# Performance work log

Measured on AMD Instinct MI355X. Metric: run time of the kernel, lower is better.

The kernel has to match this reference:

```python
import math
import jax
import jax.numpy as jnp
from jax import lax
import numpy as np


D_MODEL = 2048
BATCH = 4
SEQ = 4096
DEPTH = 2

GRID_W = 64
CTX_LEN = 256
EPS = 1e-6
N_AB = (DEPTH + 1) // 2
N_CD = DEPTH // 2
D_FF = 4 * D_MODEL

RWKV_HEADS = 16
RWKV_HD = 64
RWKV_W = RWKV_HEADS * RWKV_HD
DECAY_LORA = 96
AAA_LORA = 96
GATE_LORA = 256
RWKV_COLS = 3 * RWKV_W + DECAY_LORA + AAA_LORA + GATE_LORA
GN_EPS = 64e-5

S5_W = 1024
S5_P = 16
S5_G = S5_W // S5_P
S5_N = 64
AB_IN = RWKV_COLS + S5_W
AB_MIX = RWKV_W + S5_W

SSD_HEADS = 32
SSD_HD = 64
SSD_W = SSD_HEADS * SSD_HD
SSD_GROUPS = 4
SSD_N = 128
SSD_CHUNK = 128
CONV_W = 5
XBC_W = SSD_W + 2 * SSD_GROUPS * SSD_N

ATT_HEADS = 16
KV_HEADS = 4
ATT_HD = 64
ATT_Q_W = ATT_HEADS * ATT_HD
ATT_KV_W = KV_HEADS * ATT_HD
WINDOW = 128
ATT_BLOCK = 128
ROPE_BASE = 10000.0

CD_IN = SSD_W + XBC_W + 2 * SSD_HEADS + ATT_Q_W + 2 * ATT_KV_W
CD_MIX = SSD_W + ATT_Q_W


def rmsnorm(x, g):
    xf = x.astype(jnp.float32)
    xf = xf * lax.rsqrt(jnp.mean(xf * xf, axis=-1, keepdims=True) + EPS)
    return xf.astype(x.dtype) * g


def modulate(h, shift, scale):
    return h * (1 + scale) + shift


def squared_relu_mlp(h, w1, w2):
    return jnp.square(jax.nn.relu(h @ w1)) @ w2


def token_shift(h, mu):
    prev = jnp.pad(h[:, :-1], ((0, 0), (1, 0), (0, 0)))
    nxt = jnp.pad(h[:, 1:], ((0, 0), (0, 1), (0, 0)))
    return h + mu[0] * (prev - h) + mu[1] * (nxt - h)


def dwconv_centred(h, w, b):
    pad = w.shape[0] // 2
    y = lax.conv_general_dilated(h, w[:, None, :], window_strides=(1,), padding=((pad, pad),),
                                 dimension_numbers=('NWC', 'WIO', 'NWC'), feature_group_count=h.shape[-1])
    return y + b


def rwkv7_scan(S0, r, w, k, v, kk, a, reverse):
    def step(S, inp):
        r_t, w_t, k_t, v_t, kk_t, a_t = inp
        s_kk = jnp.einsum('bhvk,bhk->bhv', S, kk_t)
        S = (S * w_t[:, :, None, :] - s_kk[..., None] * (kk_t * a_t)[:, :, None, :]
             + v_t[..., None] * k_t[:, :, None, :])
        return S, jnp.einsum('bhvk,bhk->bhv', S, r_t)
    xs = tuple(jnp.moveaxis(t, 1, 0) for t in (r, w, k, v, kk, a))
    S_fin, ys = lax.scan(step, S0, xs, reverse=reverse)
    return S_fin, jnp.moveaxis(ys, 0, 1)


def rwkv7_mix(p, S0, w0, w_up, a0, a_up, g_up, k_k, k_a, r_k, ln_g, ln_b):
    Bsz, L, _ = p.shape
    W = RWKV_W
    r, k, v, xw, xa, xg = jnp.split(p, [W, 2 * W, 3 * W, 3 * W + DECAY_LORA, 3 * W + DECAY_LORA + AAA_LORA], axis=-1)
    heads = lambda t: t.reshape(Bsz, L, RWKV_HEADS, RWKV_HD)
    g = jax.nn.sigmoid(xg) @ g_up
    kk = heads(k * k_k).astype(jnp.float32)
    kk = (kk / jnp.maximum(jnp.sqrt(jnp.sum(kk * kk, axis=-1, keepdims=True)), 1e-12)).astype(p.dtype)
    rh, vh = heads(r), heads(v)
    y = jnp.zeros_like(rh)
    bonus = jnp.zeros_like(rh)
    finals = []
    for d in range(2):
        w_log = -jax.nn.softplus(-(w0[d] + jnp.tanh(xw) @ w_up[d])) - 0.5
        decay = jnp.exp(-jnp.exp(w_log))
        a = jax.nn.sigmoid(a0[d] + xa @ a_up[d])
        kd = heads(k * (1 + (a - 1) * k_a))
        S_fin, yd = rwkv7_scan(S0[d], rh, heads(decay), kd, vh, kk, heads(a), reverse=(d == 1))
        y = y + yd
        bonus = bonus + jnp.sum(rh * kd * r_k, axis=-1, keepdims=True) * vh
        finals.append(S_fin)
    yf = y.astype(jnp.float32)
    mean = jnp.mean(yf, axis=-1, keepdims=True)
    var = jnp.mean(jnp.square(yf - mean), axis=-1, keepdims=True)
    yn = ((yf - mean) * lax.rsqrt(var + GN_EPS)).astype(p.dtype).reshape(Bsz, L, W)
    out = (yn * ln_g + ln_b + bonus.reshape(Bsz, L, W)) * g
    return out, (finals[0], finals[1])


def _cplx_combine(e1, e2):
    a1r, a1i, b1r, b1i = e1
    a2r, a2i, b2r, b2i = e2
    return (a2r * a1r - a2i * a1i, a2r * a1i + a2i * a1r,
            a2r * b1r - a2i * b1i + b2r, a2r * b1i + a2i * b1r + b2i)


def s5_scan(ug, A_re, A_im, log_dt, B_re, B_im, h0, reverse):
    lam_re = jnp.minimum(A_re, -1e-4)
    dt = jnp.exp(log_dt)[:, None]
    mag = jnp.exp(lam_re * dt)
    ab_re, ab_im = mag * jnp.cos(A_im * dt), mag * jnp.sin(A_im * dt)
    den = lam_re * lam_re + A_im * A_im
    f_re = ((ab_re - 1) * lam_re + ab_im * A_im) / den
    f_im = (ab_im * lam_re - (ab_re - 1) * A_im) / den
    bb_re = f_re[..., None] * B_re - f_im[..., None] * B_im
    bb_im = f_re[..., None] * B_im + f_im[..., None] * B_re
    if reverse:
        ug = jnp.flip(ug, 1)
    bu_re = jnp.einsum('blgp,gnp->blgn', ug, bb_re)
    bu_im = jnp.einsum('blgp,gnp->blgn', ug, bb_im)
    h0_re, h0_im = h0
    bu_re = bu_re.at[:, 0].add(ab_re * h0_re - ab_im * h0_im)
    bu_im = bu_im.at[:, 0].add(ab_re * h0_im + ab_im * h0_re)
    a_re = jnp.broadcast_to(ab_re, bu_re.shape)
    a_im = jnp.broadcast_to(ab_im, bu_im.shape)
    _, _, h_re, h_im = lax.associative_scan(_cplx_combine, (a_re, a_im, bu_re, bu_im), axis=1)
    final = (h_re[:, -1], h_im[:, -1])
    if reverse:
        h_re, h_im = jnp.flip(h_re, 1), jnp.flip(h_im, 1)
    return h_re, h_im, final


def s5_mix(u, h0, A_re, A_im, log_dt, B_re, B_im, C_re, C_im, D_skip, glu_w, glu_b):
    Bsz, L, _ = u.shape
    ug = u.reshape(Bsz, L, S5_G, S5_P)
    y = D_skip * u
    finals = []
    for d in range(2):
        h_re, h_im, fin = s5_scan(ug, A_re[d], A_im[d], log_dt[d], B_re[d], B_im[d], h0[d], reverse=(d == 1))
        yd = jnp.einsum('blgn,gpn->blgp', h_re, C_re[d]) - jnp.einsum('blgn,gpn->blgp', h_im, C_im[d])
        y = y + yd.reshape(Bsz, L, S5_W)
        finals.append(fin)
    y = jax.nn.gelu(y)
    y = y * jax.nn.sigmoid(y @ glu_w + glu_b)
    return y, (finals[0], finals[1])


def ssd_chunked(x, dt, A, Bm, Cm, h0):
    Bsz, L, H, P = x.shape
    G, N = Bm.shape[2], Bm.shape[3]
    R = H // G
    Q = SSD_CHUNK
    nc = L // Q
    xc = x.reshape(Bsz, nc, Q, G, R, P)
    dtc = dt.reshape(Bsz, nc, Q, G, R)
    Bc = Bm.reshape(Bsz, nc, Q, G, N)
    Cc = Cm.reshape(Bsz, nc, Q, G, N)
    A_cum = jnp.cumsum(dtc * A.reshape(G, R), axis=2)
    lower = jnp.tril(jnp.ones((Q, Q), dtype=bool))
    seg = A_cum[:, :, :, None] - A_cum[:, :, None, :]
    decay_ls = jnp.exp(jnp.where(lower[None, None, :, :, None, None], seg, -jnp.inf))
    cb = jnp.einsum('bclgn,bcsgn->bclsg', Cc, Bc)
    w_ls = cb[..., None] * decay_ls * dtc[:, :, None]
    y_diag = jnp.einsum('bclsgr,bcsgrp->bclgrp', w_ls, xc)
    to_end = jnp.exp(A_cum[:, :, -1:] - A_cum) * dtc
    states = jnp.einsum('bcsgn,bcsgr,bcsgrp->bcgrpn', Bc, to_end, xc)
    chunk_decay = jnp.exp(A_cum[:, :, -1])

    def step(h, inp):
        st, dec = inp
        return h * dec[..., None, None] + st, h

    h_fin, h_in = lax.scan(step, h0.reshape(Bsz, G, R, P, N),
                           (jnp.moveaxis(states, 1, 0), jnp.moveaxis(chunk_decay, 1, 0)))
    h_in = jnp.moveaxis(h_in, 0, 1)
    y_off = jnp.einsum('bclgn,bcgrpn,bclgr->bclgrp', Cc, h_in, jnp.exp(A_cum))
    return (y_diag + y_off).reshape(Bsz, L, H, P), h_fin.reshape(Bsz, H, P, N)


def ssd_mix(z, xbc, dt_raw, h0f, h0b, conv_w, conv_b, A_log, dt_bias, D_skip, norm_g):
    Bsz, L, _ = z.shape
    xbc = jax.nn.silu(dwconv_centred(xbc, conv_w, conv_b))
    xs, Bm, Cm = jnp.split(xbc, [SSD_W, SSD_W + SSD_GROUPS * SSD_N], axis=-1)
    xh = xs.reshape(Bsz, L, SSD_HEADS, SSD_HD)
    Bm = Bm.reshape(Bsz, L, SSD_GROUPS, SSD_N)
    Cm = Cm.reshape(Bsz, L, SSD_GROUPS, SSD_N)
    dt = jax.nn.softplus(dt_raw.reshape(Bsz, L, 2, SSD_HEADS) + dt_bias)
    A = -jnp.exp(A_log)
    flip = lambda t: jnp.flip(t, 1)
    y_f, hf = ssd_chunked(xh, dt[:, :, 0], A[0], Bm, Cm, h0f)
    y_b, hb = ssd_chunked(flip(xh), flip(dt[:, :, 1]), A[1], flip(Bm), flip(Cm), h0b)
    y = y_f + flip(y_b) + D_skip[:, None] * xh
    y = y.reshape(Bsz, L, SSD_W) * jax.nn.silu(z)
    yg = y.reshape(Bsz, L, SSD_GROUPS, SSD_W // SSD_GROUPS).astype(jnp.float32)
    yg = yg * lax.rsqrt(jnp.mean(yg * yg, axis=-1, keepdims=True) + EPS)
    return yg.reshape(Bsz, L, SSD_W).astype(z.dtype) * norm_g, hf, hb


def axial_rope_tables(rows):
    nf = ATT_HD // 4
    inv_freq = ROPE_BASE ** (-jnp.arange(nf, dtype=jnp.float32) / nf)
    row_id = jnp.repeat(jnp.arange(rows, dtype=jnp.float32), GRID_W)
    col_id = jnp.tile(jnp.arange(GRID_W, dtype=jnp.float32), rows)
    ang = jnp.stack([row_id[:, None] * inv_freq, col_id[:, None] * inv_freq], axis=1)
    return jnp.cos(ang), jnp.sin(ang)


def apply_rope(x, cos, sin):
    Bsz, L, H, D = x.shape
    xr = x.reshape(Bsz, L, H, 2, 2, D // 4)
    x1, x2 = xr[..., 0, :], xr[..., 1, :]
    c = cos[None, :, None].astype(x.dtype)
    s = sin[None, :, None].astype(x.dtype)
# ... rest of the reference not shown
```

## Files before the change

### kernel.hip

```cpp
#include <hip/hip_runtime.h>
#include <hip/hip_cooperative_groups.h>
#include <cstdio>
namespace cg = cooperative_groups;

typedef unsigned short u16;
using bf16x8 = __attribute__((ext_vector_type(8))) short;
using f32x4 = __attribute__((ext_vector_type(4))) float;
#define DEVI __device__ __forceinline__

constexpr int NB = 4, SEQ = 4096, CL = 256, LT = SEQ + CL, T = NB * LT, D = 2048, DFF = 8192;
constexpr int AB_IN = 4544, AB_INP = 4608, CD_IN = 6720, CD_INP = 6912;
constexpr int NTH = 512, NWV = 8;
constexpr int RCOLS = 3520;

constexpr size_t al256(size_t x) { return (x + 255) & ~(size_t)255; }
constexpr size_t OFF_MOD = 0;
constexpr size_t OFF_CX = al256(OFF_MOD + 2 * 5 * 12288 * 4);
constexpr size_t OFF_RK = al256(OFF_CX + (size_t)NB * CL * D * 4);
constexpr size_t OFF_DT = al256(OFF_RK + (size_t)2 * T * 16 * 4);
constexpr size_t OFF_S5E = al256(OFF_DT + (size_t)2 * T * 32 * 4);
constexpr size_t OFF_W16 = al256(OFF_S5E + (size_t)NB * 64 * 2 * 68 * 128 * 4);
constexpr size_t W_W1 = 0, W_W2 = 33554432, W_L = 67108864;
constexpr size_t W0_IN = W_L, W0_OUT = W0_IN + (size_t)AB_INP * D * 2, W0_LORA = W0_OUT + (size_t)D * D * 2,
                 W0_GLU = W0_LORA + (size_t)5120 * 512 * 2;
// ... 77 lines not shown
}
DEVI const float* inrow_ptr(const Params& p, int row) {
  int b = row / LT, pos = row - b * LT;
  return pos < CL ? p.ctx + (size_t)(b * CL + pos) * D : p.x + (size_t)(b * SEQ + pos - CL) * D;
}
DEVI int dirpos(int d, int j) { return d == 0 ? j : (j < CL ? CL - 1 - j : LT + CL - 1 - j); }
DEVI const float* mod_ptr(const Params& p, int layer, int row, int idx) {
  int b = row / LT, pos = row - b * LT;
  int r = pos < CL ? 4 : b;
  return (const float*)(p.ws + OFF_MOD) + (size_t)(layer * 5 + r) * 12288 + idx * 2048;
}

DEVI void tjob(const float* __restrict__ src, u16* __restrict__ dst, int K, int N, int Npad, int& t, int& off, int nb,
               char* smem) {
  float* sm = (float*)smem;
  int kt = (K + 63) / 64, nt = Npad / 256, ntiles = kt * nt;
  int tid = threadIdx.x;
  while (t < off + ntiles) {
    int lt = t - off;
    int tk = lt % kt, tn = lt / kt;
    int k0 = tk * 64, n0 = tn * 256;
    float4 v[8];
#pragma unroll
    for (int i = 0; i < 8; ++i) {
      int idx = i * 512 + tid;
      int kk = idx >> 6, c4 = idx & 63;
      v[i] = make_float4(0.f, 0.f, 0.f, 0.f);
      if (k0 + kk < K && n0 + c4 * 4 < N) v[i] = *(const float4*)(src + (size_t)(k0 + kk) * N + n0 + c4 * 4);
    }
    __syncthreads();
#pragma unroll
    for (int i = 0; i < 8; ++i) {
      int idx = i * 512 + tid;
      int kk = idx >> 6, c4 = idx & 63;
      float* d = sm + kk * 257 + c4 * 4;
      d[0] = v[i].x; d[1] = v[i].y; d[2] = v[i].z; d[3] = v[i].w;
    }
    __syncthreads();
#pragma unroll
    for (int i = 0; i < 4; ++i) {
      int gidx = i * 512 + tid;
      int nl = gidx >> 3, kg = gidx & 7;
      if (k0 + kg * 8 < K) {
        unsigned w[4];
#pragma unroll
        for (int j = 0; j < 4; ++j) w[j] = pack2(sm[(kg * 8 + 2 * j) * 257 + nl], sm[(kg * 8 + 2 * j + 1) * 257 + nl]);
        *(uint4*)(dst + (size_t)(n0 + nl) * K + k0 + kg * 8) = make_uint4(w[0], w[1], w[2], w[3]);
      }
    }
    t += nb;
  }
  off += ntiles;
}

DEVI void lora_w_job(const Params& p, u16* dst, int bid, int nb) {
  for (int it = bid * NTH + threadIdx.x; it < 5120 * 64; it += nb * NTH) {
    int n = it % 5120, kg = it / 5120;
    int blk = n >> 10, nn = n & 1023;
    unsigned w[4];
#pragma unroll
    for (int j = 0; j < 4; ++j) {
      float v[2];
#pragma unroll
      for (int e = 0; e < 2; ++e) {
        int k = kg * 8 + j * 2 + e;
        float x = 0.f;
        if (blk < 2) { if (k < 96) x = p.rwkv_w_up[((size_t)blk * 96 + k) * 1024 + nn]; }
        else if (blk < 4) { if (k >= 96 && k < 192) x = p.rwkv_a_up[((size_t)(blk - 2) * 96 + (k - 96)) * 1024 + nn]; }
        else { if (k >= 192 && k < 448) x = p.rwkv_g_up[(size_t)(k - 192) * 1024 + nn]; }
        v[e] = x;
      }
      w[j] = pack2(v[0], v[1]);
    }
    *(uint4*)(dst + (size_t)n * 512 + kg * 8) = make_uint4(w[0], w[1], w[2], w[3]);
  }
}

DEVI void ph_convert(const Params& p, int layer, int bid, int nb, char* smem) {
  char* w16 = p.ws + OFF_W16;
  int t = bid, off = 0;
  tjob(p.mlp_w1 + (size_t)layer * D * DFF, (u16*)(w16 + W_W1), D, DFF, DFF, t, off, nb, smem);
  tjob(p.mlp_w2 + (size_t)layer * D * DFF, (u16*)(w16 + W_W2), DFF, D, D, t, off, nb, smem);
  if (layer == 0) {
    tjob(p.ab_w_in, (u16*)(w16 + W0_IN), D, AB_IN, AB_INP, t, off, nb, smem);
    tjob(p.ab_w_out, (u16*)(w16 + W0_OUT), D, D, D, t, off, nb, smem);
    tjob(p.s5_glu_w, (u16*)(w16 + W0_GLU), 1024, 1024, 1024, t, off, nb, smem);
    lora_w_job(p, (u16*)(w16 + W0_LORA), bid, nb);
  } else {
    tjob(p.cd_w_in, (u16*)(w16 + W1_IN), D, CD_IN, CD_INP, t, off, nb, smem);
    tjob(p.cd_w_out, (u16*)(w16 + W1_OUT), 3072, D, D, t, off, nb, smem);
  }
  __syncthreads();
}

DEVI void ph_mod(const Params& p, int bid, int nb, char* smem) {
  if (bid >= 384) return;
  float* cond = (float*)smem;
  float* red = cond + 5 * 2048;
  int tid = threadIdx.x;
  for (int i = tid; i < 5 * 2048; i += NTH) {
    int r = i >> 11, k = i & 2047;
    float c = r < 4 ? p.c[r * 2048 + k] : p.c_ctx[k];
    cond[i] = c / (1.f + expf(-c));
  }
  __syncthreads();
  int cgp = tid & 15, ks = tid >> 4, lane = tid & 63, wid = tid >> 6;
  float* MOD = (float*)(p.ws + OFF_MOD);
  for (int item = bid; item < 384; item += nb) {
    int l = item / 192, n0 = (item % 192) * 64;
    const float* W = p.ada_w + (size_t)l * 2048 * 12288 + n0 + cgp * 4;
    float acc[5][4];
#pragma unroll
    for (int r = 0; r < 5; ++r)
#pragma unroll
      for (int j = 0; j < 4; ++j) acc[r][j] = 0.f;
#pragma unroll 8
    for (int i = 0; i < 64; ++i) {
      int k = ks + 32 * i;
      float4 w = *(const float4*)(W + (size_t)k * 12288);
#pragma unroll
      for (int r = 0; r < 5; ++r) {
        float c = cond[r * 2048 + k];
        acc[r][0] += c * w.x; acc[r][1] += c * w.y; acc[r][2] += c * w.z; acc[r][3] += c * w.w;
      }
    }
#pragma unroll
    for (int r = 0; r < 5; ++r)
#pragma unroll
      for (int j = 0; j < 4; ++j) {
        float v = acc[r][j];
        v += __shfl_xor(v, 16);
        v += __shfl_xor(v, 32);
        acc[r][j] = v;
      }
    if (lane < 16) {
#pragma unroll
      for (int r = 0; r < 5; ++r)
#pragma unroll
        for (int j = 0; j < 4; ++j) red[(wid * 16 + cgp) * 20 + r * 4 + j] = acc[r][j];
    }
    __syncthreads();
    for (int o = tid; o < 320; o += NTH) {
      int r = o >> 6, col = o & 63;
      int ci = col >> 2, j = col & 3;
      float sacc = 0.f;
#pragma unroll
      for (int w = 0; w < 8; ++w) sacc += red[(w * 16 + ci) * 20 + r * 4 + j];
      MOD[(size_t)(l * 5 + r) * 12288 + n0 + col] = sacc + p.ada_b[l * 12288 + n0 + col];
    }
    __syncthreads();
  }
}

DEVI void ph_norm(const Params& p, int layer, int which, bool src_in, bool xonly, int bid, int nb) {
  int wid = threadIdx.x >> 6, lane = threadIdx.x & 63;
  const float* gam = (which == 0 ? p.norm1_g : p.norm2_g) + layer * D;
  u16* H = (u16*)(p.ws + OFF_H);
  int nrows = xonly ? NB * SEQ : T;
  for (int it = bid * NWV + wid; it < nrows; it += nb * NWV) {
    int row = xonly ? (it / SEQ) * LT + CL + (it % SEQ) : it;
    const float* src = src_in ? inrow_ptr(p, row) : xrow_ptr(p, row);
    const float* sh = mod_ptr(p, layer, row, which * 3 + 0);
    const float* sc = mod_ptr(p, layer, row, which * 3 + 1);
    float4 v[8];
    float ss = 0.f;
#pragma unroll
    for (int i = 0; i < 8; ++i) {
      v[i] = *(const float4*)(src + (i * 64 + lane) * 4);
      ss += v[i].x * v[i].x + v[i].y * v[i].y + v[i].z * v[i].z + v[i].w * v[i].w;
    }
    ss = wave_sum(ss);
    float rs = rsqrtf(ss * (1.f / D) + 1e-6f);
#pragma unroll
    for (int i = 0; i < 8; ++i) {
      int c = (i * 64 + lane) * 4;
      float4 g = *(const float4*)(gam + c);
      float4 s1 = *(const float4*)(sc + c);
      float4 s0 = *(const float4*)(sh + c);
      float a0 = v[i].x * rs * g.x * (1.f + s1.x) + s0.x;
      float a1 = v[i].y * rs * g.y * (1.f + s1.y) + s0.y;
      float a2 = v[i].z * rs * g.z * (1.f + s1.z) + s0.z;
      float a3 = v[i].w * rs * g.w * (1.f + s1.w) + s0.w;
      *(uint2*)(H + (size_t)row * D + c) = make_uint2(pack2(a0, a1), pack2(a2, a3));
    }
  }
}

#define LAS __attribute__((address_space(3)))
typedef unsigned u32x4 __attribute__((ext_vector_type(4)));
constexpr int BM = 256, BK = 64, HALF = 128, HTB = HALF * BK * 2, STAGE_BYTES = 8 * HTB, NXCD = 8, WGM = 8;
DEVI int lds_byte(int r, int c) {
  const int st = (r >> 4) * 2 + (c >> 5), rr = r & 15, cc = c & 31, ob = rr * 64 + cc * 2;
  return st * 1024 + (ob ^ (((ob >> 9) & 1) << 5));
}
DEVI void stage_rc(int b, int& R, int& C) {
  const int st = b / 1024, sb = b % 1024, swz = sb ^ (((sb >> 9) & 1) << 5);
  R = (st >> 1) * 16 + swz / 64;
  C = (st & 1) * 32 + (swz % 64) / 2;
}
DEVI int perm32(int rho) { const int n = rho >> 4, i = rho & 15; return 8 * (i >> 2) + 4 * n + (i & 3); }
struct Unit { int pm, pn; };
struct Gemm { const u16* A; const u16* Bt; int K; };
struct Order {
  int nM, nN, nwg, G, c, xonly;
  DEVI void init(int nM_, int nN_, int G_, int c_, int xonly_) { nM = nM_; nN = nN_; nwg = nM * nN; G = G_; c = c_; xonly = xonly_; }
  DEVI bool next(int i, Unit& u) const {
    const long L = (long)i * G + c;
    if (xonly == 2 && L >= nwg) {
      const int idx = (int)L - nwg;
      if (idx >= 64) return false;
      const int t = idx >> 2;
      u.pm = (idx & 3) * 17; u.pn = t < 13 ? 8 + t : 11 + t;
      return true;
    }
    if (L >= nwg) return false;
    int wgid = (int)L;
    { const int q = nwg / NXCD, r = nwg % NXCD, xcd = wgid % NXCD, off = wgid / NXCD; wgid = (xcd < r ? xcd * (q + 1) : r * (q + 1) + (xcd - r) * q) + off; }
    const int nig = WGM * nN, gid = wgid / nig, fm = gid * WGM, gsz = (nM - fm) < WGM ? (nM - fm) : WGM;
    int pm = fm + ((wgid % nig) % gsz);
    u.pn = (wgid % nig) / gsz;
    u.pm = xonly ? (pm >> 4) * 17 + 1 + (pm & 15) : pm;
    return true;
  }
};
DEVI bf16x8 mk_bf16x8(unsigned a, unsigned b, unsigned c, unsigned d) {
  u32x4 v = {a, b, c, d};
  return __builtin_bit_cast(bf16x8, v);
}
DEVI unsigned cvt_pk_bf16(float lo, float hi) { unsigned r; asm volatile("v_cvt_pk_bf16_f32 %0, %1, %2" : "=v"(r) : "v"(lo), "v"(hi)); return r; }

template <int ACT>
struct EpiBf16 {
  static constexpr bool PERM = true;
  u16* O; int ldc; int split_cols; size_t split_stride;
  DEVI void operator()(const f32x4 (&acc)[2][2][4][2], const Unit& u, int wr, int wc, int fr, int fq) const {
    const int row0 = u.pm * BM + wr * 64 + fr;
    int colt = u.pn * BM;
    u16* base = O;
    if (split_cols) { const int t = colt / split_cols; base += (size_t)t * split_stride; colt -= t * split_cols; }
    const int col0 = colt + wc * 32 + 8 * fq;
#pragma unroll
    for (int ai = 0; ai < 2; ++ai)
#pragma unroll
      for (int m = 0; m < 4; ++m) {
        u16* rowp = base + (size_t)(row0 + ai * HALF + m * 16) * ldc + col0;
#pragma unroll
        for (int bj = 0; bj < 2; ++bj) {
          f32x4 v0 = acc[ai][bj][m][0], v1 = acc[ai][bj][m][1];
          if (ACT == 1) {
#pragma unroll
            for (int j = 0; j < 4; ++j) { float a = fmaxf(v0[j], 0.f), b = fmaxf(v1[j], 0.f); v0[j] = a * a; v1[j] = b * b; }
          }
          u32x4 w;
          w.x = cvt_pk_bf16(v0[0], v0[1]); w.y = cvt_pk_bf16(v0[2], v0[3]); w.z = cvt_pk_bf16(v1[0], v1[1]); w.w = cvt_pk_bf16(v1[2], v1[3]);
          *(u32x4*)(rowp + bj * HALF) = w;
        }
      }
  }
};
struct EpiGlu {
  static constexpr bool PERM = true;
  const u16* YG; u16* CAT; const float* bias;
  DEVI void operator()(const f32x4 (&acc)[2][2][4][2], const Unit& u, int wr, int wc, int fr, int fq) const {
    const int row0 = u.pm * BM + wr * 64 + fr;
    const int col0 = u.pn * BM + wc * 32 + 8 * fq;
#pragma unroll
    for (int ai = 0; ai < 2; ++ai)
#pragma unroll
      for (int m = 0; m < 4; ++m) {
        const size_t row = (size_t)(row0 + ai * HALF + m * 16);
#pragma unroll
        for (int bj = 0; bj < 2; ++bj) {
          const int col = col0 + bj * HALF;
          u32x4 yv = *(const u32x4*)(YG + row * 1024 + col);
          f32x4 b0 = *(const f32x4*)(bias + col), b1 = *(const f32x4*)(bias + col + 4);
          f32x4 v0 = acc[ai][bj][m][0] + b0, v1 = acc[ai][bj][m][1] + b1;
          float y[8];
          unsigned yw[4] = {yv.x, yv.y, yv.z, yv.w};
#pragma unroll
          for (int j = 0; j < 4; ++j) { y[2 * j] = __uint_as_float(yw[j] << 16); y[2 * j + 1] = __uint_as_float(yw[j] & 0xFFFF0000u); }
          u32x4 w;
          w.x = cvt_pk_bf16(y[0] * sigmoidf(v0[0]), y[1] * sigmoidf(v0[1]));
          w.y = cvt_pk_bf16(y[2] * sigmoidf(v0[2]), y[3] * sigmoidf(v0[3]));
          w.z = cvt_pk_bf16(y[4] * sigmoidf(v1[0]), y[5] * sigmoidf(v1[1]));
          w.w = cvt_pk_bf16(y[6] * sigmoidf(v1[2]), y[7] * sigmoidf(v1[3]));
          *(u32x4*)(CAT + row * D + 1024 + col) = w;
        }
      }
  }
};
struct EpiResid {
  static constexpr bool PERM = false;
  Params p; int layer, gidx, from_in;
  DEVI void operator()(const f32x4 (&acc)[2][2][4][2], const Unit& u, int wr, int wc, int fr, int fq) const {
    const int row0 = u.pm * BM + wr * 64 + fr, col0 = u.pn * BM + wc * 32 + 4 * fq;
    const float* gate = mod_ptr(p, layer, row0, gidx);
    f32x4 gv[2][2];
#pragma unroll
    for (int bj = 0; bj < 2; ++bj)
#pragma unroll
      for (int n = 0; n < 2; ++n) gv[bj][n] = *(const f32x4*)(gate + col0 + bj * HALF + n * 16);
#pragma unroll
    for (int ai = 0; ai < 2; ++ai)
#pragma unroll
      for (int m = 0; m < 4; ++m) {
        const int row = row0 + ai * HALF + m * 16;
        float* dst = xrow_ptr(p, row) + col0;
        const float* src = from_in ? inrow_ptr(p, row) + col0 : dst;
#pragma unroll
        for (int bj = 0; bj < 2; ++bj)
#pragma unroll
          for (int n = 0; n < 2; ++n) {
            f32x4 sv = *(const f32x4*)(src + bj * HALF + n * 16);
            *(f32x4*)(dst + bj * HALF + n * 16) = sv + gv[bj][n] * acc[ai][bj][m][n];
          }
      }
  }
};

template <class Epi>
DEVI void gemm_phase(LAS unsigned char* lds, const Gemm g, const Order& S, const Epi& E) {
  const int tid = threadIdx.x, wid = __builtin_amdgcn_readfirstlane(tid >> 6), lane = tid & 63, wr = wid >> 2, wc = wid & 3, fr = lane & 15, fq = lane >> 4;
  const int K = g.K, nt = K / BK;
  unsigned voffA[2], voffB[2];
#pragma unroll
  for (int i = 0; i < 2; ++i) {
    int R, C;
    stage_rc(tid * 16 + i * 8192, R, C);
    const int Rb = Epi::PERM ? ((R & ~31) + perm32(R & 31)) : R;
    voffA[i] = (unsigned)(R * K + C) * 2u;
    voffB[i] = (unsigned)(Rb * K + C) * 2u;
  }
  const size_t kstep = (size_t)(BK * 2);
  const size_t hstep = (size_t)HALF * K * 2;
  const size_t tstep = 2 * hstep;
  const unsigned ldsw = (unsigned)wid * 1024u;
  const int aoff = lds_byte(wr * 64 + fr, fq * 8), boff = lds_byte(wc * 32 + fr, fq * 8);
#define PG8_SA(b, h) (((b) * 2 + (h)) * HTB)
#define PG8_SB(b, h) ((4 + (b) * 2 + (h)) * HTB)
#define PG8_STAGE(bufoff, gbase, voff) do { _Pragma("unroll") for (int _i = 0; _i < 2; ++_i) \
        __builtin_amdgcn_global_load_lds((const unsigned*)((const char*)(gbase) + (voff)[_i]), (LAS unsigned*)(lds + (bufoff) + ldsw + _i * 8192), 16, 0, 0); } while (0)
#define PG8_LDA(dst, b, h) do { _Pragma("unroll") for (int m = 0; m < 4; ++m) _Pragma("unroll") for (int k = 0; k < 2; ++k) dst[m][k] = *(const LAS bf16x8*)(lds + PG8_SA(b, h) + aoff + m * 2048 + k * 1024); } while (0)
#define PG8_LDB(dst, b, h) do { _Pragma("unroll") for (int n = 0; n < 2; ++n) _Pragma("unroll") for (int k = 0; k < 2; ++k) dst[n][k] = *(const LAS bf16x8*)(lds + PG8_SB(b, h) + boff + n * 2048 + k * 1024); } while (0)
#define PG8_MMA(ai, bj, At, Bt) do { __builtin_amdgcn_s_setprio(1); _Pragma("unroll") for (int m = 0; m < 4; ++m) _Pragma("unroll") for (int n = 0; n < 2; ++n) _Pragma("unroll") for (int k = 0; k < 2; ++k) \
        acc[ai][bj][m][n] = __builtin_amdgcn_mfma_f32_16x16x32_bf16(Bt[n][k], At[m][k], acc[ai][bj][m][n], 0, 0, 0); __builtin_amdgcn_s_setprio(0); } while (0)
#define PG8_WAIT_V(n) asm volatile("s_waitcnt vmcnt(" #n ")" ::: "memory")
#define PG8_WAIT_L(n) asm volatile("s_waitcnt lgkmcnt(" #n ")" ::: "memory")
#define PG8_BAR __builtin_amdgcn_s_barrier()
#define PG8_SCHED __builtin_amdgcn_sched_barrier(0)
  Unit cur, nxt;
  int ui = 0;
  if (!S.next(0, cur)) return;
  f32x4 acc[2][2][4][2];
#pragma unroll
  for (int a = 0; a < 2; ++a)
#pragma unroll
    for (int b = 0; b < 2; ++b)
#pragma unroll
      for (int m = 0; m < 4; ++m)
#pragma unroll
        for (int n = 0; n < 2; ++n) acc[a][b][m][n] = (f32x4){0.f, 0.f, 0.f, 0.f};
  bf16x8 At[4][2], B0[2][2], B1[2][2];
  const char* cA = (const char*)g.A + (size_t)cur.pm * tstep;
  const char* cB = (const char*)g.Bt + (size_t)cur.pn * tstep;
  PG8_STAGE(PG8_SB(0, 0), cB, voffB); PG8_STAGE(PG8_SA(0, 0), cA, voffA); PG8_STAGE(PG8_SB(0, 1), cB + hstep, voffB); PG8_STAGE(PG8_SA(0, 1), cA + hstep, voffA);
  if (wr == 1) PG8_BAR;
  PG8_WAIT_V(4); PG8_BAR;
  PG8_STAGE(PG8_SB(1, 0), cB + kstep, voffB); PG8_STAGE(PG8_SA(1, 0), cA + kstep, voffA); PG8_STAGE(PG8_SB(1, 1), cB + hstep + kstep, voffB);
  PG8_WAIT_V(6); PG8_BAR;
  for (;;) {
    const bool has_next = S.next(ui + 1, nxt);
    const char* nA = has_next ? (const char*)g.A + (size_t)nxt.pm * tstep : cA;
    const char* nB = has_next ? (const char*)g.Bt + (size_t)nxt.pn * tstep : cB;
    for (int t = 0; t < nt; t += 2) {
      const bool last = (t == nt - 2);
      const char* a1 = cA + (size_t)(t + 1) * kstep;
      const char* a2 = last ? nA : cA + (size_t)(t + 2) * kstep;
      const char* b2 = last ? nB : cB + (size_t)(t + 2) * kstep;
      const char* a3 = a2 + kstep;
      const char* b3 = b2 + kstep;
      PG8_LDB(B0, 0, 0); PG8_SCHED; PG8_LDA(At, 0, 0); PG8_STAGE(PG8_SA(1, 1), a1 + hstep, voffA);
      PG8_WAIT_L(8); PG8_BAR; PG8_WAIT_L(0); PG8_MMA(0, 0, At, B0); PG8_BAR; PG8_SCHED;
      PG8_LDB(B1, 0, 1); PG8_STAGE(PG8_SB(0, 0), b2, voffB);
      PG8_BAR; PG8_WAIT_L(0); PG8_MMA(0, 1, At, B1); PG8_BAR;
      PG8_LDA(At, 0, 1); PG8_STAGE(PG8_SA(0, 0), a2, voffA);
      PG8_BAR; PG8_WAIT_L(0); PG8_MMA(1, 0, At, B0); PG8_BAR; PG8_SCHED;
      PG8_STAGE(PG8_SB(0, 1), b2 + hstep, voffB);
      PG8_WAIT_V(6); PG8_BAR; PG8_MMA(1, 1, At, B1); PG8_BAR;
      PG8_LDB(B0, 1, 0); PG8_SCHED; PG8_LDA(At, 1, 0); PG8_STAGE(PG8_SA(0, 1), a2 + hstep, voffA);
      PG8_WAIT_L(8); PG8_BAR; PG8_WAIT_L(0); PG8_MMA(0, 0, At, B0); PG8_BAR; PG8_SCHED;
      PG8_LDB(B1, 1, 1); PG8_STAGE(PG8_SB(1, 0), b3, voffB);
      PG8_BAR; PG8_WAIT_L(0); PG8_MMA(0, 1, At, B1); PG8_BAR;
      PG8_LDA(At, 1, 1); PG8_STAGE(PG8_SA(1, 0), a3, voffA);
      PG8_BAR; PG8_WAIT_L(0); PG8_MMA(1, 0, At, B0); PG8_BAR; PG8_SCHED;
      PG8_STAGE(PG8_SB(1, 1), b3 + hstep, voffB);
      PG8_WAIT_V(6); PG8_BAR; PG8_MMA(1, 1, At, B1); PG8_BAR;
    }
    E(acc, cur, wr, wc, fr, fq);
    if (!has_next) break;
#pragma unroll
    for (int a = 0; a < 2; ++a)
#pragma unroll
      for (int b = 0; b < 2; ++b)
#pragma unroll
        for (int m = 0; m < 4; ++m)
#pragma unroll
          for (int n = 0; n < 2; ++n) acc[a][b][m][n] = (f32x4){0.f, 0.f, 0.f, 0.f};
    cur = nxt; cA = nA; cB = nB; ++ui;
  }
  PG8_WAIT_V(0);
  if (wr == 0) PG8_BAR;
  PG8_BAR;
#undef PG8_SA
#undef PG8_SB
#undef PG8_STAGE
#undef PG8_LDA
#undef PG8_LDB
#undef PG8_MMA
#undef PG8_WAIT_V
#undef PG8_WAIT_L
#undef PG8_BAR
#undef PG8_SCHED
}

struct S5C {
  float ab_re, ab_im;
  float bb_re[16], bb_im[16];
};
DEVI void s5_consts(const Params& p, int d, int g, int n, S5C& c) {
  int ix = (d * 64 + g) * 64 + n;
  float lam = fminf(p.s5_A_re[ix], -1e-4f), aim = p.s5_A_im[ix];
  float dt = expf(p.s5_log_dt[d * 64 + g]);
  float mag = expf(lam * dt), sn, cs;
  sincosf(aim * dt, &sn, &cs);
  c.ab_re = mag * cs;
  c.ab_im = mag * sn;
  float den = lam * lam + aim * aim;
  float f_re = ((c.ab_re - 1.f) * lam + c.ab_im * aim) / den;
  float f_im = (c.ab_im * lam - (c.ab_re - 1.f) * aim) / den;
  const float4* br = (const float4*)(p.s5_B_re + (size_t)ix * 16);
  const float4* bi = (const float4*)(p.s5_B_im + (size_t)ix * 16);
#pragma unroll
  for (int q = 0; q < 4; ++q) {
    float4 r = br[q], i = bi[q];
    c.bb_re[q * 4 + 0] = f_re * r.x - f_im * i.x; c.bb_im[q * 4 + 0] = f_re * i.x + f_im * r.x;
    c.bb_re[q * 4 + 1] = f_re * r.y - f_im * i.y; c.bb_im[q * 4 + 1] = f_re * i.y + f_im * r.y;
    c.bb_re[q * 4 + 2] = f_re * r.z - f_im * i.z; c.bb_im[q * 4 + 2] = f_re * i.z + f_im * r.z;
    c.bb_re[q * 4 + 3] = f_re * r.w - f_im * i.w; c.bb_im[q * 4 + 3] = f_re * i.w + f_im * r.w;
  }
}
DEVI void load_u16x16(const u16* ptr, float* u) {
  uint4 a = *(const uint4*)ptr, b = *(const uint4*)(ptr + 8);
  unsigned w[8] = {a.x, a.y, a.z, a.w, b.x, b.y, b.z, b.w};
#pragma unroll
  for (int i = 0; i < 8; ++i) {
    u[2 * i] = __uint_as_float(w[i] << 16);
    u[2 * i + 1] = __uint_as_float(w[i] & 0xFFFF0000u);
  }
}
DEVI int s5_cu(int d, int q) { return d == 0 ? q : (q < 4 ? 3 - q : 71 - q); }
DEVI int s5_q(int d, int cu) { return d == 0 ? cu : (cu < 4 ? 3 - cu : 71 - cu); }

DEVI void ph_s5_pass1(const Params& p, int gw, int nw, char* smem) {
  int lane = threadIdx.x & 63;
  u16* Us = (u16*)smem + (threadIdx.x >> 6) * 1024;
  const u16* P = (const u16*)(p.ws + OFF_BIG + B0_P);
  float* E = (float*)(p.ws + OFF_S5E);
  for (int task = gw; task < NB * 64 * 2 * 68; task += nw) {
    int q = task % 68, d = (task / 68) & 1, g = (task / 136) & 63, b = task / (136 * 64);
    S5C c;
    s5_consts(p, d, g, lane, c);
    int cu = s5_cu(d, q);
    {
      const u16* up = P + (size_t)(b * LT + cu * 64 + lane) * AB_INP + RCOLS + g * 16;
      uint4 u0 = *(const uint4*)up, u1 = *(const uint4*)(up + 8);
      wave_lds_fence();
      *(uint4*)(Us + lane * 16) = u0;
      *(uint4*)(Us + lane * 16 + 8) = u1;
      wave_lds_fence();
    }
    float hr = 0.f, hi = 0.f;
    for (int i = 0; i < 64; ++i) {
      int tl = d == 0 ? i : 63 - i;
      float u[16];
      load_u16x16(Us + tl * 16, u);
      float br = 0.f, bi = 0.f;
#pragma unroll
      for (int k = 0; k < 16; ++k) { br += c.bb_re[k] * u[k]; bi += c.bb_im[k] * u[k]; }
      float nr = c.ab_re * hr - c.ab_im * hi + br;
      float ni = c.ab_re * hi + c.ab_im * hr + bi;
      hr = nr; hi = ni;
    }
    size_t ei = ((((size_t)(b * 64 + g) * 2 + d) * 68 + q) * 64 + lane) * 2;
    *(float2*)(E + ei) = make_float2(hr, hi);
  }
}

DEVI void ph_s5_prefix(const Params& p, int gw, int nw) {
  const int lane = threadIdx.x & 63;
  float* E = (float*)(p.ws + OFF_S5E);
  for (int task = gw; task < NB * 64 * 2; task += nw) {
    const int d = task & 1, g = (task >> 1) & 63, b = task >> 7;
    const int ix = (d * 64 + g) * 64 + lane;
    const float lam = fminf(p.s5_A_re[ix], -1e-4f), aim = p.s5_A_im[ix];
    const float dt = expf(p.s5_log_dt[d * 64 + g]);
    const float mag = expf(lam * dt);
    float sn, cs;
    sincosf(aim * dt, &sn, &cs);
    float qr = mag * cs, qi = mag * sn;
#pragma unroll
    for (int sq = 0; sq < 6; ++sq) { float t0 = qr * qr - qi * qi, t1 = 2.f * qr * qi; qr = t0; qi = t1; }
    float* Eb = E + (((size_t)(b * 64 + g) * 2 + d) * 68) * 128 + lane * 2;
    float sr = 0.f, si = 0.f;
#pragma unroll 4
    for (int q = 0; q < 68; ++q) {
      float2 e = *(const float2*)(Eb + (size_t)q * 128);
      *(float2*)(Eb + (size_t)q * 128) = make_float2(sr, si);
      float nr = qr * sr - qi * si + e.x, ni = qr * si + qi * sr + e.y;
      sr = nr; si = ni;
    }
  }
}

DEVI void ph_s5_pass2(const Params& p, int gw, int nw, char* smem) {
  typedef float f32x2 __attribute__((ext_vector_type(2)));
  const int lane = threadIdx.x & 63, wid = threadIdx.x >> 6;
// ... 712 lines not shown
        *(uint2*)(op + dt * 16) = make_uint2(cvt_pk_bf16(O[dt][nt][0] * inv, O[dt][nt][1] * inv), cvt_pk_bf16(O[dt][nt][2] * inv, O[dt][nt][3] * inv));
    }
  }
}

DEVI void ph_ssd_combine(const Params& p, int gw, int nw) {
  int lane = threadIdx.x & 63;
  const u16* P = (const u16*)(p.ws + OFF_BIG + B1_P);
  const u16* XBC = (const u16*)(p.ws + OFF_BIG + B1_XBC);
  const u16* YF = (const u16*)(p.ws + OFF_H);
  const u16* YB = (const u16*)(p.ws + OFF_BIG + B1_YB);
  u16* CAT = (u16*)(p.ws + OFF_BIG + B1_CAT);
  for (int it = gw; it < NB * SEQ * 4; it += nw) {
    int grp = it & 3, tok = it >> 2;
    int row = (tok / SEQ) * LT + CL + (tok % SEQ);
    int ch = grp * 512 + lane * 8;
    float dsk = p.ssd_D[ch >> 6];
    uint4 yf = *(const uint4*)(YF + (size_t)row * 2048 + ch), yb = *(const uint4*)(YB + (size_t)row * 2048 + ch);
    uint4 xv = *(const uint4*)(XBC + (size_t)row * 3072 + ch), zv = *(const uint4*)(P + (size_t)row * CD_INP + ch);
    unsigned a[4] = {yf.x, yf.y, yf.z, yf.w}, bq[4] = {yb.x, yb.y, yb.z, yb.w}, xq[4] = {xv.x, xv.y, xv.z, xv.w},
             zq[4] = {zv.x, zv.y, zv.z, zv.w};
    float y[8];
    float ss = 0.f;
#pragma unroll
    for (int i = 0; i < 4; ++i) {
#pragma unroll
      for (int e = 0; e < 2; ++e) {
        float f = e ? __uint_as_float(a[i] & 0xFFFF0000u) : __uint_as_float(a[i] << 16);
        float bb = e ? __uint_as_float(bq[i] & 0xFFFF0000u) : __uint_as_float(bq[i] << 16);
        float xx = e ? __uint_as_float(xq[i] & 0xFFFF0000u) : __uint_as_float(xq[i] << 16);
        float zz = e ? __uint_as_float(zq[i] & 0xFFFF0000u) : __uint_as_float(zq[i] << 16);
        float v = (f + bb + dsk * xx) * (zz * sigmoidf(zz));
        y[i * 2 + e] = v;
        ss += v * v;
      }
    }
    ss = wave_sum(ss);
    float sc = rsqrtf(ss * (1.f / 512.f) + 1e-6f);
    float4 g0 = *(const float4*)(p.ssd_norm_g + ch), g1 = *(const float4*)(p.ssd_norm_g + ch + 4);
    *(uint4*)(CAT + (size_t)row * 3072 + ch) =
        make_uint4(pack2(y[0] * sc * g0.x, y[1] * sc * g0.y), pack2(y[2] * sc * g0.z, y[3] * sc * g0.w),
                   pack2(y[4] * sc * g1.x, y[5] * sc * g1.y), pack2(y[6] * sc * g1.z, y[7] * sc * g1.w));
  }
}

DEVI void ph_final(const Params& p, int gw, int nw) {
  int lane = threadIdx.x & 63;
  for (int it = gw; it < NB * SEQ; it += nw) {
    float* row = p.out + (size_t)it * D;
    float4 v[8];
    float ss = 0.f;
#pragma unroll
    for (int i = 0; i < 8; ++i) {
      v[i] = *(const float4*)(row + (i * 64 + lane) * 4);
      ss += v[i].x * v[i].x + v[i].y * v[i].y + v[i].z * v[i].z + v[i].w * v[i].w;
    }
    ss = wave_sum(ss);
    float rs = rsqrtf(ss * (1.f / D) + 1e-6f);
#pragma unroll
    for (int i = 0; i < 8; ++i) {
      int c = (i * 64 + lane) * 4;
      float4 g = *(const float4*)(p.final_g + c);
      *(float4*)(row + c) = make_float4(v[i].x * rs * g.x, v[i].y * rs * g.y, v[i].z * rs * g.z, v[i].w * rs * g.w);
    }
  }
}

#include <vector>

#define XB_TMO      128
#define XB_XCNT(j)  (256  + 64 * (j))
#define XB_XSUB(j)  (1280 + 64 * (j))
#define XB_XGEN(j)  (2304 + 64 * (j))
#define XB_TOP      3328
#define XB_TOPGEN   3392
#define XCD_BAR_WORDS 3456
#define XB_SPIN_CAP (1u << 21)

__device__ __forceinline__ unsigned xb_ld(unsigned* p)              { return __hip_atomic_load(p, __ATOMIC_RELAXED, __HIP_MEMORY_SCOPE_AGENT); }
__device__ __forceinline__ unsigned xb_add(unsigned* p, unsigned v) { return __hip_atomic_fetch_add(p, v, __ATOMIC_RELAXED, __HIP_MEMORY_SCOPE_AGENT); }
__device__ __forceinline__ unsigned xb_xcc_id() { return (unsigned)__builtin_amdgcn_s_getreg((3 << 11) | 20) & 0xFu; }
#define XB_SPIN(cond, bar) do { unsigned _sp = 0; while (cond) { __builtin_amdgcn_s_sleep(1); \
    if ((++_sp & 255u) == 0u) { if (xb_ld(&(bar)[XB_TMO])) break; if (_sp > XB_SPIN_CAP) { atomicAdd(&(bar)[XB_TMO], 1u); break; } } } } while (0)

struct XcdBarrier {
    unsigned* bar; unsigned x;
    volatile LAS unsigned* st;
};

__device__ __forceinline__ XcdBarrier xcd_barrier_post(unsigned* bar, volatile LAS unsigned* st) {
    XcdBarrier b; b.bar = bar; b.x = xb_xcc_id(); b.st = st;
    if (threadIdx.x == 0) (void)xb_add(&bar[XB_XCNT(b.x)], 1u);
    return b;
}
__device__ __forceinline__ void xcd_barrier_complete(unsigned* bar, unsigned x, unsigned& nloc, unsigned& nx) {
    const unsigned G = gridDim.x * gridDim.y * gridDim.z;
    unsigned sum, cnt, mine, sp = 0u;
    for (;;) {
        sum = 0u; cnt = 0u; mine = 0u;
#pragma unroll
        for (unsigned j = 0; j < 16; ++j) { const unsigned c = xb_ld(&bar[XB_XCNT(j)]); sum += c; cnt += (c > 0u) ? 1u : 0u; mine = (j == x) ? c : mine; }
        if (sum == G) break;
        __builtin_amdgcn_s_sleep(1);
        if ((++sp & 255u) == 0u) { if (xb_ld(&bar[XB_TMO])) break; if (sp > XB_SPIN_CAP) { atomicAdd(&bar[XB_TMO], 1u); break; } }
    }
    nloc = mine > 0u ? mine : 1u; nx = cnt > 0u ? cnt : 1u;
}

__device__ __forceinline__ void xcd_barrier(const XcdBarrier& b) {
    asm volatile("s_waitcnt vmcnt(0)" ::: "memory");
    __syncthreads();
    if (threadIdx.x == 0) {
        unsigned* bar = b.bar;
        __builtin_amdgcn_s_waitcnt(0);
        unsigned nloc = b.st[0], nx = b.st[1];
        if (nloc == 0u) { xcd_barrier_complete(bar, b.x, nloc, nx); b.st[0] = nloc; b.st[1] = nx; }
        const unsigned old = xb_add(&bar[XB_XSUB(b.x)], 1u);
        const unsigned gen = old / nloc;
        if (old + 1u == (gen + 1u) * nloc) {
            __builtin_amdgcn_fence(__ATOMIC_RELEASE, "agent");
            asm volatile("s_waitcnt vmcnt(0)" ::: "memory");
            const unsigned og = xb_add(&bar[XB_TOP], 1u);
            const unsigned tg = og / nx;
            if (og + 1u == (tg + 1u) * nx) xb_add(&bar[XB_TOPGEN], 1u);
            else XB_SPIN(xb_ld(&bar[XB_TOPGEN]) == tg, bar);
            __builtin_amdgcn_fence(__ATOMIC_ACQUIRE, "agent");
            xb_add(&bar[XB_XGEN(b.x)], 1u);
            asm volatile("s_waitcnt vmcnt(0)" ::: "memory");
        } else {
            XB_SPIN(xb_ld(&bar[XB_XGEN(b.x)]) == gen, bar);
            __builtin_amdgcn_fence(__ATOMIC_ACQUIRE, "agent");
            asm volatile("s_waitcnt vmcnt(0)" ::: "memory");
        }
    }
    __syncthreads();
}


#ifndef REPEAT_MASK
#define REPEAT_MASK 0
#endif
#ifndef PROBE_K
#define PROBE_K -1
#define PROBE_ID 0
#endif
constexpr int NPH = 21;
constexpr int SMEM_BYTES = STAGE_BYTES + 16;

template <class Epi>
DEVI void run_gemm(const Params& p, LAS unsigned char* lds, const u16* A, const u16* Bt, int K, int nN, int xonly, int bid, int nb,
                   const Epi& E) {
  Order S;
  S.init(xonly ? 64 : 68, nN, nb, bid, xonly);
  Gemm g{A, Bt, K};
  gemm_phase(lds, g, S, E);
}

DEVI void run_phase(const Params& p, int ph, int bid, int nb, char* smem, LAS unsigned char* lds) {
  char* ws = p.ws;
  u16* H = (u16*)(ws + OFF_H);
  const int gw = bid * NWV + (threadIdx.x >> 6), nw = nb * NWV;
#ifdef ONLY_PHASE
  ph = ONLY_PHASE;
#endif
  switch (ph) {
    case 0:
      ph_mod(p, bid, nb, smem);
      __syncthreads();
      ph_convert(p, 0, bid, nb, smem);
      break;
    case 1: ph_norm(p, 0, 0, true, false, bid, nb); break;
    case 2:
      run_gemm(p, lds, H, (const u16*)(ws + OFF_W16 + W0_IN), D, AB_INP / 256, 0, bid, nb,
               EpiBf16<0>{(u16*)(ws + OFF_BIG + B0_P), AB_INP, 0, 0});
      break;
    case 3:
      ph_lora_in(p, bid, nb);
      ph_s5_pass1(p, gw, nw, smem);
      break;
    case 4:
      ph_s5_prefix(p, gw, nw);
      run_gemm(p, lds, (const u16*)(ws + OFF_BIG + B0_LIN), (const u16*)(ws + OFF_W16 + W0_LORA), 512, 20, 0, bid, nb,
               EpiBf16<0>{(u16*)(ws + OFF_BIG + B0_WL), 1024, 1024, (size_t)T * 1024});
      break;
    case 5:
      if (bid < 128) ph_rwkv_scan(p, bid, smem);
      else ph_s5_pass2(p, (bid - 128) * NWV + (threadIdx.x >> 6), (nb - 128) * NWV, smem);
      break;
    case 6:
      ph_rwkv_post(p, gw, nw);
      run_gemm(p, lds, (const u16*)(ws + OFF_BIG + B0_YG), (const u16*)(ws + OFF_W16 + W0_GLU), 1024, 4, 0, bid, nb,
               EpiGlu{(const u16*)(ws + OFF_BIG + B0_YG), H, p.s5_glu_b});
      break;
    case 7:
      run_gemm(p, lds, H, (const u16*)(ws + OFF_W16 + W0_OUT), D, 8, 0, bid, nb, EpiResid{p, 0, 2, 1});
      break;
    case 8: ph_norm(p, 0, 1, false, false, bid, nb); break;
    case 9:
      run_gemm(p, lds, H, (const u16*)(ws + OFF_W16 + W_W1), D, 32, 0, bid, nb, EpiBf16<1>{(u16*)(ws + OFF_BIG), DFF, 0, 0});
      break;
    case 10:
      run_gemm(p, lds, (const u16*)(ws + OFF_BIG), (const u16*)(ws + OFF_W16 + W_W2), DFF, 8, 0, bid, nb, EpiResid{p, 0, 5, 0});
      break;
    case 11:
      ph_convert(p, 1, bid, nb, smem);
      ph_norm(p, 1, 0, false, false, bid, nb);
      break;
    case 12:
      run_gemm(p, lds, H, (const u16*)(ws + OFF_W16 + W1_IN), D, CD_INP / 256, 2, bid, nb,
               EpiBf16<0>{(u16*)(ws + OFF_BIG + B1_P), CD_INP, 0, 0});
      break;
    case 13: ph_cd_prep(p, bid, nb, smem); break;
    case 14:
      ph_ssd_scan(p, bid, smem);
      __syncthreads();
      ph_attn(p, bid, nb, smem);
      break;
    case 15: ph_ssd_combine(p, gw, nw); break;
    case 16:
      run_gemm(p, lds, (const u16*)(ws + OFF_BIG + B1_CAT), (const u16*)(ws + OFF_W16 + W1_OUT), 3072, 8, 1, bid, nb,
               EpiResid{p, 1, 2, 0});
      break;
    case 17: ph_norm(p, 1, 1, false, true, bid, nb); break;
    case 18:
      run_gemm(p, lds, H, (const u16*)(ws + OFF_W16 + W_W1), D, 32, 1, bid, nb, EpiBf16<1>{(u16*)(ws + OFF_BIG), DFF, 0, 0});
      break;
    case 19:
      run_gemm(p, lds, (const u16*)(ws + OFF_BIG), (const u16*)(ws + OFF_W16 + W_W2), DFF, 8, 1, bid, nb, EpiResid{p, 1, 5, 0});
      break;
    case 20: ph_final(p, gw, nw); break;
    case 105:
      if (bid >= 128) ph_s5_pass2(p, (bid - 128) * NWV + (threadIdx.x >> 6), (nb - 128) * NWV, smem);
      break;
    case 205:
      if (bid < 128) ph_rwkv_scan(p, bid, smem);
      break;
    case 114: ph_ssd_scan(p, bid, smem); break;
    case 214: ph_attn(p, bid, nb, smem); break;
    default: break;
  }
}

__global__ void __launch_bounds__(512, 2) fwd_megakernel(Params p) {
  extern __shared__ __attribute__((aligned(16))) unsigned char shm[];
  char* smem = (char*)shm;
  LAS unsigned char* lds = (LAS unsigned char*)shm;
  cg::grid_group grid = cg::this_grid();
  volatile LAS unsigned* bst = (volatile LAS unsigned*)(lds + STAGE_BYTES);
  if (threadIdx.x < 4) bst[threadIdx.x] = 0u;
  __syncthreads();
  const XcdBarrier xb = xcd_barrier_post((unsigned*)(p.ws + OFF_BAR), bst);
#define GSYNC(k) do { if ((k) == 0) grid.sync(); else xcd_barrier(xb); } while (0)
#define PHASE(k)                                                    \
  if (p.ph_lo <= (k) && (k) < p.ph_hi) {                            \
    run_phase(p, (k), blockIdx.x, gridDim.x, smem, lds);            \
    if ((REPEAT_MASK >> (k)) & 1) {                                 \
      GSYNC(k);                                                     \
      run_phase(p, (k), blockIdx.x, gridDim.x, smem, lds);          \
    }                                                               \
    if ((k) == PROBE_K) {                                           \
      GSYNC(k);                                                     \
      run_phase(p, PROBE_ID, blockIdx.x, gridDim.x, smem, lds);     \
    }                                                               \
    if ((k) + 1 < p.ph_hi) GSYNC(k);                                \
  }
  PHASE(0) PHASE(1) PHASE(2) PHASE(3) PHASE(4) PHASE(5) PHASE(6) PHASE(7) PHASE(8) PHASE(9) PHASE(10)
  PHASE(11) PHASE(12) PHASE(13) PHASE(14) PHASE(15) PHASE(16) PHASE(17) PHASE(18) PHASE(19) PHASE(20)
#undef PHASE
}

#ifndef SINGLE_LAUNCH
#define SINGLE_LAUNCH 1
#endif

extern "C" void kernel_launch(void* const* d_in, const int* in_sizes, int n_in, void* d_out, int out_size, void* d_ws,
                              size_t ws_size, hipStream_t stream) {
  if (ws_size < WS_NEEDED) {
    fprintf(stderr, "workspace too small: %zu < %zu\n", ws_size, (size_t)WS_NEEDED);
    return;
  }
  Params p{};
  const float** fp = (const float**)&p;
  for (int i = 0; i < 43; ++i) fp[i] = (const float*)d_in[i];
  p.out = (float*)d_out;
  p.ws = (char*)d_ws;
  static int grid_blocks = 0;
  if (!grid_blocks) {
    int dev = 0, cus = 0, per_cu = 0;
    hipGetDevice(&dev);
    hipDeviceGetAttribute(&cus, hipDeviceAttributeMultiprocessorCount, dev);
    hipFuncSetAttribute((const void*)fwd_megakernel, hipFuncAttributeMaxDynamicSharedMemorySize, SMEM_BYTES);
    hipOccupancyMaxActiveBlocksPerMultiprocessor(&per_cu, fwd_megakernel, NTH, SMEM_BYTES);
    if (per_cu > 1) per_cu = 1;
    grid_blocks = cus * per_cu;
  }
  hipMemsetAsync((char*)d_ws + OFF_BAR, 0, BAR_BYTES, stream);
#if SINGLE_LAUNCH
  p.ph_lo = 0;
  p.ph_hi = NPH;
  void* args[] = {&p};
  hipError_t e = hipLaunchCooperativeKernel((void*)fwd_megakernel, dim3(grid_blocks), dim3(NTH), args, SMEM_BYTES, stream);
  if (e != hipSuccess) fprintf(stderr, "cooperative launch failed: %s (grid %d)\n", hipGetErrorString(e), grid_blocks);
#else
  for (int ph = 0; ph < NPH; ++ph) {
    p.ph_lo = ph;
    p.ph_hi = ph + 1;
    fwd_megakernel<<<256, NTH, SMEM_BYTES, stream>>>(p);
  }
#endif
}
```

Before: 6.133 ms.

## Split-K the context-row W2 GEMM and fold partial sums into next norm

The layer-0 MLP down-projection now runs over the main sequence rows only. The context rows (256 per batch) are computed as a separate split-K GEMM with 8 K-slices of 1024, writing fp32 partial tiles to a workspace buffer. The following norm phase sums those partials, scales them by the gate, and adds them to the context residual before normalizing. This exposes more work units for the small context tail to improve load balance across workgroups. In exchange it adds fp32 partial traffic and extra reads in the norm phase.

Measured after the change: 6.068 ms. About the same (-1.1%).

```diff
diff --git a/kernel.hip b/kernel.hip
--- a/kernel.hip
+++ b/kernel.hip
@@ -253,7 +253,7 @@
   }
 }
 
-DEVI void ph_norm(const Params& p, int layer, int which, bool src_in, bool xonly, int bid, int nb) {
+DEVI void ph_norm(const Params& p, int layer, int which, bool src_in, bool xonly, int bid, int nb, bool add_part = false) {
   int wid = threadIdx.x >> 6, lane = threadIdx.x & 63;
   const float* gam = (which == 0 ? p.norm1_g : p.norm2_g) + layer * D;
   u16* H = (u16*)(p.ws + OFF_H);
@@ -266,10 +266,25 @@
     float4 v[8];
     float ss = 0.f;
 #pragma unroll
-    for (int i = 0; i < 8; ++i) {
-      v[i] = *(const float4*)(src + (i * 64 + lane) * 4);
-      ss += v[i].x * v[i].x + v[i].y * v[i].y + v[i].z * v[i].z + v[i].w * v[i].w;
-    }
+    for (int i = 0; i < 8; ++i) v[i] = *(const float4*)(src + (i * 64 + lane) * 4);
+    if (add_part && (row % LT) < CL) {
+      const float* g2 = mod_ptr(p, layer - 1, row, 5);
+      const float* part = (const float*)(p.ws + OFF_BIG + 300000000) + (size_t)((row / LT) * CL + (row % LT)) * 2048;
+#pragma unroll
+      for (int i = 0; i < 8; ++i) {
+        const int c = (i * 64 + lane) * 4;
+        float4 acc = make_float4(0.f, 0.f, 0.f, 0.f);
+#pragma unroll
+        for (int ks = 0; ks < 8; ++ks) {
+          float4 q = *(const float4*)(part + (size_t)ks * (1024 * 2048) + c);
+          acc.x += q.x; acc.y += q.y; acc.z += q.z; acc.w += q.w;
+        }
+        float4 gg = *(const float4*)(g2 + c);
+        v[i].x += gg.x * acc.x; v[i].y += gg.y * acc.y; v[i].z += gg.z * acc.z; v[i].w += gg.w * acc.w;
+      }
+    }
+#pragma unroll
+    for (int i = 0; i < 8; ++i) ss += v[i].x * v[i].x + v[i].y * v[i].y + v[i].z * v[i].z + v[i].w * v[i].w;
     ss = wave_sum(ss);
     float rs = rsqrtf(ss * (1.f / D) + 1e-6f);
 #pragma unroll
@@ -300,13 +315,19 @@
   C = (st & 1) * 32 + (swz % 64) / 2;
 }
 DEVI int perm32(int rho) { const int n = rho >> 4, i = rho & 15; return 8 * (i >> 2) + 4 * n + (i & 3); }
-struct Unit { int pm, pn; };
-struct Gemm { const u16* A; const u16* Bt; int K; };
+struct Unit { int pm, pn, koff; };
+struct Gemm { const u16* A; const u16* Bt; int K; int ld; };
 struct Order {
   int nM, nN, nwg, G, c, xonly;
   DEVI void init(int nM_, int nN_, int G_, int c_, int xonly_) { nM = nM_; nN = nN_; nwg = nM * nN; G = G_; c = c_; xonly = xonly_; }
   DEVI bool next(int i, Unit& u) const {
     const long L = (long)i * G + c;
+    u.koff = 0;
+    if (xonly == 3) {
+      if (L >= 4 * nN * 8) return false;
+      u.pm = ((int)L & 3) * 17; u.pn = ((int)L >> 2) % nN; u.koff = ((int)L / (4 * nN)) * 1024;
+      return true;
+    }
     if (xonly == 2 && L >= nwg) {
       const int idx = (int)L - nwg;
       if (idx >= 64) return false;
@@ -419,10 +440,30 @@
   }
 };
 
+constexpr size_t B_PART = 300000000;
+struct EpiPartial {
+  static constexpr bool PERM = false;
+  float* PART;
+  DEVI void operator()(const f32x4 (&acc)[2][2][4][2], const Unit& u, int wr, int wc, int fr, int fq) const {
+    const int lrow0 = (u.pm / 17) * 256 + wr * 64 + fr, col0 = u.pn * BM + wc * 32 + 4 * fq;
+    float* base = PART + (size_t)(u.koff >> 10) * (1024 * 2048);
+#pragma unroll
+    for (int ai = 0; ai < 2; ++ai)
+#pragma unroll
+      for (int m = 0; m < 4; ++m) {
+        float* dst = base + (size_t)(lrow0 + ai * HALF + m * 16) * 2048 + col0;
+#pragma unroll
+        for (int bj = 0; bj < 2; ++bj)
+#pragma unroll
+          for (int n = 0; n < 2; ++n) *(f32x4*)(dst + bj * HALF + n * 16) = acc[ai][bj][m][n];
+      }
+  }
+};
+
 template <class Epi>
 DEVI void gemm_phase(LAS unsigned char* lds, const Gemm g, const Order& S, const Epi& E) {
   const int tid = threadIdx.x, wid = __builtin_amdgcn_readfirstlane(tid >> 6), lane = tid & 63, wr = wid >> 2, wc = wid & 3, fr = lane & 15, fq = lane >> 4;
-  const int K = g.K, nt = K / BK;
+  const int K = g.ld, nt = g.K / BK;
   unsigned voffA[2], voffB[2];
 #pragma unroll
   for (int i = 0; i < 2; ++i) {
@@ -462,8 +503,8 @@
 #pragma unroll
         for (int n = 0; n < 2; ++n) acc[a][b][m][n] = (f32x4){0.f, 0.f, 0.f, 0.f};
   bf16x8 At[4][2], B0[2][2], B1[2][2];
-  const char* cA = (const char*)g.A + (size_t)cur.pm * tstep;
-  const char* cB = (const char*)g.Bt + (size_t)cur.pn * tstep;
+  const char* cA = (const char*)g.A + (size_t)cur.pm * tstep + (size_t)cur.koff * 2;
+  const char* cB = (const char*)g.Bt + (size_t)cur.pn * tstep + (size_t)cur.koff * 2;
   PG8_STAGE(PG8_SB(0, 0), cB, voffB); PG8_STAGE(PG8_SA(0, 0), cA, voffA); PG8_STAGE(PG8_SB(0, 1), cB + hstep, voffB); PG8_STAGE(PG8_SA(0, 1), cA + hstep, voffA);
   if (wr == 1) PG8_BAR;
   PG8_WAIT_V(4); PG8_BAR;
@@ -471,8 +512,8 @@
   PG8_WAIT_V(6); PG8_BAR;
   for (;;) {
     const bool has_next = S.next(ui + 1, nxt);
-    const char* nA = has_next ? (const char*)g.A + (size_t)nxt.pm * tstep : cA;
-    const char* nB = has_next ? (const char*)g.Bt + (size_t)nxt.pn * tstep : cB;
+    const char* nA = has_next ? (const char*)g.A + (size_t)nxt.pm * tstep + (size_t)nxt.koff * 2 : cA;
+    const char* nB = has_next ? (const char*)g.Bt + (size_t)nxt.pn * tstep + (size_t)nxt.koff * 2 : cB;
     for (int t = 0; t < nt; t += 2) {
       const bool last = (t == nt - 2);
       const char* a1 = cA + (size_t)(t + 1) * kstep;
@@ -1491,7 +1532,7 @@
                    const Epi& E) {
   Order S;
   S.init(xonly ? 64 : 68, nN, nb, bid, xonly);
-  Gemm g{A, Bt, K};
+  Gemm g{A, Bt, xonly == 3 ? 1024 : K, K};
   gemm_phase(lds, g, S, E);
 }
 
@@ -1539,11 +1580,13 @@
       run_gemm(p, lds, H, (const u16*)(ws + OFF_W16 + W_W1), D, 32, 0, bid, nb, EpiBf16<1>{(u16*)(ws + OFF_BIG), DFF, 0, 0});
       break;
     case 10:
-      run_gemm(p, lds, (const u16*)(ws + OFF_BIG), (const u16*)(ws + OFF_W16 + W_W2), DFF, 8, 0, bid, nb, EpiResid{p, 0, 5, 0});
+      run_gemm(p, lds, (const u16*)(ws + OFF_BIG), (const u16*)(ws + OFF_W16 + W_W2), DFF, 8, 1, bid, nb, EpiResid{p, 0, 5, 0});
+      run_gemm(p, lds, (const u16*)(ws + OFF_BIG), (const u16*)(ws + OFF_W16 + W_W2), DFF, 8, 3, bid, nb,
+               EpiPartial{(float*)(ws + OFF_BIG + B_PART)});
       break;
     case 11:
       ph_convert(p, 1, bid, nb, smem);
-      ph_norm(p, 1, 0, false, false, bid, nb);
+      ph_norm(p, 1, 0, false, false, bid, nb, true);
       break;
     case 12:
       run_gemm(p, lds, H, (const u16*)(ws + OFF_W16 + W1_IN), D, CD_INP / 256, 2, bid, nb,
```
